# Optimization experiments

Measured on AMD Instinct MI355X. Metric: run time of the kernel, lower is better.

The kernel has to match this reference:

```python
import math
import jax
import jax.numpy as jnp
from jax import lax

D_MODEL = 1024
BATCH = 2
SEQ = 8192
DEPTH = 2

GRID_W = 64
CTX_LEN = 256
EPS = 1e-6
F32 = jnp.float32

F_GROUPS = 4
F_GROUP_DIM = D_MODEL // 16
F_WIDTH = F_GROUPS * F_GROUP_DIM
DA_HEADS = 4
DA_QK_DIM = D_MODEL // 16
DA_V_DIM = 2 * DA_QK_DIM
DA_QK_WIDTH = DA_HEADS * 2 * DA_QK_DIM
DA_WIDTH = DA_HEADS * DA_V_DIM
ATT_SCALE = DA_QK_DIM ** -0.5
QBLOCK = 128
ROPE_BASE = 10000.0
CV_WIDTH = D_MODEL // 4
CONV_TAPS = 31
POOL_WINDOWS = (2, 4, 8, 16)
P_GROUP_DIM = D_MODEL // 16
P_WIDTH = len(POOL_WINDOWS) * P_GROUP_DIM
N_BRANCH = 4
D_FF = ((8 * D_MODEL // 3 + 127) // 128) * 128
FFN_TAPS = 3

OFF_F = 0
OFF_Q = OFF_F + F_WIDTH
OFF_K = OFF_Q + DA_QK_WIDTH
OFF_V = OFF_K + DA_QK_WIDTH
OFF_C = OFF_V + DA_WIDTH
OFF_P = OFF_C + 2 * CV_WIDTH
OFF_G = OFF_P + P_WIDTH
IN_WIDTH = OFF_G + N_BRANCH * D_MODEL


def rmsnorm(x, g):
    xf = x.astype(F32)
    y = xf * lax.rsqrt(jnp.mean(xf * xf, axis=-1, keepdims=True) + EPS)
    return (y * g.astype(F32)).astype(x.dtype)


def layernorm(x, g, b):
    xf = x.astype(F32)
    mu = jnp.mean(xf, axis=-1, keepdims=True)
    var = jnp.mean(jnp.square(xf - mu), axis=-1, keepdims=True)
    return ((xf - mu) * lax.rsqrt(var + EPS) * g.astype(F32) + b.astype(F32)).astype(x.dtype)


def dwconv(x, w, b):
    taps = w.shape[0]
    pad = (taps - 1) // 2
    y = lax.conv_general_dilated(x, w[:, None, :].astype(x.dtype), (1,), [(pad, taps - 1 - pad)],
                                 dimension_numbers=('NWC', 'WIO', 'NWC'),
                                 feature_group_count=x.shape[-1])
    return y + b


def axial_tables(rows, dtype):
    nf = DA_QK_DIM // 4
    inv = ROPE_BASE ** (-jnp.arange(nf, dtype=F32) / nf)
    r = jnp.repeat(jnp.arange(rows, dtype=F32), GRID_W)
    col = jnp.tile(jnp.arange(GRID_W, dtype=F32), rows)
    ar = r[:, None] * inv
    ac = col[:, None] * inv
    sh = (rows * GRID_W, 1, 1, nf)
    return (jnp.cos(ar).reshape(sh).astype(dtype), jnp.sin(ar).reshape(sh).astype(dtype),
            jnp.cos(ac).reshape(sh).astype(dtype), jnp.sin(ac).reshape(sh).astype(dtype))


def rot_half(x, cos, sin):
    m = x.shape[-1] // 2
    x1, x2 = x[..., :m], x[..., m:]
    return jnp.concatenate([x1 * cos - x2 * sin, x2 * cos + x1 * sin], axis=-1)


def axial_rope(x, rope):
    cos_r, sin_r, cos_c, sin_c = rope
    n = x.shape[-1] // 2
    return jnp.concatenate([rot_half(x[..., :n], cos_r, sin_r), rot_half(x[..., n:], cos_c, sin_c)], axis=-1)


def diff_attention(q, k, v, lam):
    b, lq = q.shape[0], q.shape[1]
    nb = lq // QBLOCK
    qb = (q * ATT_SCALE).reshape(b, nb, QBLOCK, DA_HEADS, 2, DA_QK_DIM).swapaxes(0, 1)

    def block(qi):
        s = jnp.einsum('bqhmd,bkhmd->bhmqk', qi, k).astype(F32)
        pr = jax.nn.softmax(s, axis=-1)
        w = pr[:, :, 0] - lam * pr[:, :, 1]
        return jnp.einsum('bhqk,bkhd->bqhd', w.astype(v.dtype), v)

    o = lax.map(block, qb)
    return o.swapaxes(0, 1).reshape(b, lq, DA_HEADS, DA_V_DIM)


def fourier_mix(u):
    b, l, _ = u.shape
    ug = u.astype(F32).reshape(b, l, F_GROUPS, F_GROUP_DIM)
    y = jnp.real(jnp.fft.fft2(ug, axes=(1, 3), norm='ortho'))
    return y.reshape(b, l, F_WIDTH).astype(u.dtype)


def conformer_conv(u, dw_w, dw_b, ln_g, ln_b):
    a, gt = jnp.split(u, 2, axis=-1)
    z = a * jax.nn.sigmoid(gt)
    z = dwconv(z, dw_w, dw_b)
    z = layernorm(z, ln_g, ln_b)
    return jax.nn.silu(z)


def multiscale_pool(u, pool_w, pool_scale):
    b, l, _ = u.shape
    uf = u.astype(F32)
    csum = jnp.concatenate([jnp.zeros((b, 1, P_WIDTH), F32), jnp.cumsum(uf, axis=1)], axis=1)
    t = jnp.arange(l)
    means = []
    for g, win in enumerate(POOL_WINDOWS):
        lo = jnp.clip(t - win // 2, 0, l - 1)
        hi = jnp.clip(t + win - win // 2 - 1, 0, l - 1)
        cs = csum[..., g * P_GROUP_DIM:(g + 1) * P_GROUP_DIM]
        cnt = (hi - lo + 1).astype(F32)[None, :, None]
        means.append((cs[:, hi + 1] - cs[:, lo]) / cnt)
    d = (jnp.concatenate(means, axis=-1) - uf).astype(u.dtype)
    d = d.reshape(b, l, len(POOL_WINDOWS), P_GROUP_DIM)
    y = jnp.einsum('blgc,gcd->blgd', d, pool_w).reshape(b, l, P_WIDTH)
    return y * pool_scale


def token_mixer(p, k_ctx, v_ctx, rope, lam, lam_init, subln_g, conv_dw_w, conv_dw_b, conv_ln_g, conv_ln_b,
                pool_w, pool_scale, wo_f, wo_a, wo_c, wo_p, w_out):
    b, l, _ = p.shape
    u_f = p[..., OFF_F:OFF_Q]
    q = p[..., OFF_Q:OFF_K].reshape(b, l, DA_HEADS, 2, DA_QK_DIM)
    k = p[..., OFF_K:OFF_V].reshape(b, l, DA_HEADS, 2, DA_QK_DIM)
    v = p[..., OFF_V:OFF_C].reshape(b, l, DA_HEADS, DA_V_DIM)
    u_c = p[..., OFF_C:OFF_P]
    u_p = p[..., OFF_P:OFF_G]
    gates = jax.nn.sigmoid(p[..., OFF_G:].astype(F32)).astype(p.dtype).reshape(b, l, N_BRANCH, D_MODEL)
    if rope is None:
        keys, vals = k, v
    else:
        q = axial_rope(q, rope)
        keys = jnp.concatenate([k_ctx, axial_rope(k, rope)], axis=1)
        vals = jnp.concatenate([v_ctx, v], axis=1)
    o_a = diff_attention(q, keys, vals, lam)
    o_a = (rmsnorm(o_a, subln_g) * (1.0 - lam_init)).reshape(b, l, DA_WIDTH)
    y = (gates[:, :, 0] * (fourier_mix(u_f) @ wo_f)
         + gates[:, :, 1] * (o_a @ wo_a)
         + gates[:, :, 2] * (conformer_conv(u_c, conv_dw_w, conv_dw_b, conv_ln_g, conv_ln_b) @ wo_c)
         + gates[:, :, 3] * (multiscale_pool(u_p, pool_w, pool_scale) @ wo_p))
    return y @ w_out


def conv_ffn(h, w_up, dw_w, dw_b, w_down):
    val, gt = jnp.split(h @ w_up, 2, axis=-1)
    gt = jax.nn.gelu(dwconv(gt, dw_w, dw_b), approximate=False)
    return (val * gt) @ w_down


def setup_inputs(seed: int = 0) -> dict:
    key = jax.random.key(seed)
    ks = jax.random.split(key, 30)

    def nrm(i, shape, s):
        return jax.random.normal(ks[i], shape, F32) * s

    L, D = DEPTH, D_MODEL
    return {
        "x": nrm(0, (BATCH, SEQ, D), 1.0),
        "c": nrm(1, (BATCH, D), 1.0),
        "ctx": nrm(2, (BATCH, CTX_LEN, D), 1.0),
        "c_ctx": nrm(3, (D,), 1.0),
        "norm1_g": 1.0 + nrm(4, (L, D), 0.02),
        "norm2_g": 1.0 + nrm(5, (L, D), 0.02),
        "ada_w": nrm(6, (L, D, 6 * D), 0.5 * D ** -0.5),
        "ada_b": nrm(7, (L, 6 * D), 0.02),
        "w_in": nrm(8, (L, D, IN_WIDTH), D ** -0.5),
        "lam_q1": nrm(9, (L, DA_QK_DIM), 0.1),
        "lam_k1": nrm(10, (L, DA_QK_DIM), 0.1),
        "lam_q2": nrm(11, (L, DA_QK_DIM), 0.1),
        "lam_k2": nrm(12, (L, DA_QK_DIM), 0.1),
        "subln_g": 1.0 + nrm(13, (L, DA_V_DIM), 0.02),
        "conv_dw_w": nrm(14, (L, CONV_TAPS, CV_WIDTH), CONV_TAPS ** -0.5),
        "conv_dw_b": nrm(15, (L, CV_WIDTH), 0.02),
        "conv_ln_g": 1.0 + nrm(16, (L, CV_WIDTH), 0.02),
        "conv_ln_b": nrm(17, (L, CV_WIDTH), 0.02),
        "pool_w": nrm(18, (L, len(POOL_WINDOWS), P_GROUP_DIM, P_GROUP_DIM), P_GROUP_DIM ** -0.5),
        "pool_scale": 1.0 + nrm(19, (L, P_WIDTH), 0.02),
        "wo_f": nrm(20, (L, F_WIDTH, D), F_WIDTH ** -0.5),
        "wo_a": nrm(21, (L, DA_WIDTH, D), DA_WIDTH ** -0.5),
        "wo_c": nrm(22, (L, CV_WIDTH, D), CV_WIDTH ** -0.5),
        "wo_p": nrm(23, (L, P_WIDTH, D), P_WIDTH ** -0.5),
        "w_out": nrm(24, (L, D, D), D ** -0.5),
        "w_up": nrm(25, (L, D, 2 * D_FF), D ** -0.5),
        "ffn_dw_w": nrm(26, (L, FFN_TAPS, D_FF), FFN_TAPS ** -0.5),
        "ffn_dw_b": nrm(27, (L, D_FF), 0.02),
        "w_down": nrm(28, (L, D_FF, D), D_FF ** -0.5),
        "final_g": 1.0 + nrm(29, (D,), 0.02),
    }


def reference(x, c, ctx, c_ctx, norm1_g, norm2_g, ada_w, ada_b, w_in, lam_q1, lam_k1, lam_q2, lam_k2,
              subln_g, conv_dw_w, conv_dw_b, conv_ln_g, conv_ln_b, pool_w, pool_scale, wo_f, wo_a, wo_c,
              wo_p, w_out, w_up, ffn_dw_w, ffn_dw_b, w_down, final_g):
    b = x.shape[0]
    n_ctx = ctx.shape[1]
    rows = x.shape[1] // GRID_W
    rope = axial_tables(rows, x.dtype)
    for l in range(DEPTH):
        last = l == DEPTH - 1
        lam_init = 0.8 - 0.6 * math.exp(-0.3 * l)
        lam = (jnp.exp(jnp.sum(lam_q1[l].astype(F32) * lam_k1[l].astype(F32)))
               - jnp.exp(jnp.sum(lam_q2[l].astype(F32) * lam_k2[l].astype(F32))) + lam_init)
        mod_x = (jax.nn.silu(c) @ ada_w[l] + ada_b[l])[:, None, :]
        mod_c = (jax.nn.silu(c_ctx) @ ada_w[l] + ada_b[l])[None, None, :]
        sh1, sc1, g1, sh2, sc2, g2 = jnp.split(mod_x, 6, axis=-1)
        csh1, csc1, cg1, csh2, csc2, cg2 = jnp.split(mod_c, 6, axis=-1)

        hc = rmsnorm(ctx, norm1_g[l]) * (1.0 + csc1) + csh1
        if last:
            kv_c = hc @ w_in[l][:, OFF_K:OFF_C]
        else:
            pc = hc @ w_in[l]
            kv_c = pc[..., OFF_K:OFF_C]
        k_c = kv_c[..., :DA_QK_WIDTH].reshape(b, n_ctx, DA_HEADS, 2, DA_QK_DIM)
        v_c = kv_c[..., DA_QK_WIDTH:].reshape(b, n_ctx, DA_HEADS, DA_V_DIM)

        hx = rmsnorm(x, norm1_g[l]) * (1.0 + sc1) + sh1
        x = x + g1 * token_mixer(hx @ w_in[l], k_c, v_c, rope, lam, lam_init, subln_g[l], conv_dw_w[l],
                                 conv_dw_b[l], conv_ln_g[l], conv_ln_b[l], pool_w[l], pool_scale[l],
                                 wo_f[l], wo_a[l], wo_c[l], wo_p[l], w_out[l])
        hx2 = rmsnorm(x, norm2_g[l]) * (1.0 + sc2) + sh2
        x = x + g2 * conv_ffn(hx2, w_up[l], ffn_dw_w[l], ffn_dw_b[l], w_down[l])

        if not last:
            ctx = ctx + cg1 * token_mixer(pc, None, None, None, lam, lam_init, subln_g[l], conv_dw_w[l],
                                          conv_dw_b[l], conv_ln_g[l], conv_ln_b[l], pool_w[l], pool_scale[l],
                                          wo_f[l], wo_a[l], wo_c[l], wo_p[l], w_out[l])
            hc2 = rmsnorm(ctx, norm2_g[l]) * (1.0 + csc2) + csh2
            ctx = ctx + cg2 * conv_ffn(hc2, w_up[l], ffn_dw_w[l], ffn_dw_b[l], w_down[l])
    return rmsnorm(x, final_g)
```

## Files before the change

kernel.hip:

```cpp
#include <hip/hip_runtime.h>
#include <cstdio>
#include <cstdint>

#define LAS __attribute__((address_space(3)))
#define GAS __attribute__((address_space(1)))
typedef unsigned short bf16_t;
typedef short bf16x8 __attribute__((ext_vector_type(8)));
typedef short s16x4 __attribute__((ext_vector_type(4)));
typedef float f32x2 __attribute__((ext_vector_type(2)));
typedef float f32x4 __attribute__((ext_vector_type(4)));
typedef float f32x16 __attribute__((ext_vector_type(16)));
typedef unsigned u32x2 __attribute__((ext_vector_type(2)));
typedef unsigned u32x4 __attribute__((ext_vector_type(4)));

#ifndef ATT_V
#define ATT_V 2
#endif
#ifndef MK_N_LAUNCHES
#define MK_N_LAUNCHES 1
#endif

constexpr int DM = 1024, SEQ = 8192, NBATCH = 2, CTXL = 256;
constexpr int ML = NBATCH * SEQ;
constexpr int MC = NBATCH * CTXL;
// ... 30 lines not shown
constexpr size_t WS_END = 256 * MiB;
static_assert(WS_TW + 8192 * 8 <= WS_XC && WS_WDN + (size_t)1024 * 2816 * 2 <= WS_HX && WS_V + (size_t)MT * 512 * 2 <= WS_G && WS_G + (size_t)MT * 4096 <= WS_ACAT, "ws map 1");
static_assert(WS_ACAT + (size_t)MT * 1280 * 2 <= WS_UF && WS_UP + (size_t)MT * 256 * 2 <= WS_END && WS_GT + (size_t)MT * 2816 * 2 <= WS_H && WS_H + (size_t)MT * 2816 * 2 <= WS_END, "ws map 2");
static_assert(WS_HX + (size_t)MT * 1024 * 2 <= WS_Q && (size_t)2 * 4 * 128 * 64 * 64 * 8 <= (size_t)MT * 1024 * 2, "ws map 3");
constexpr int CW_TMO = 0, CW_CODE = 1, CW_BAR = 4096;

constexpr int RING_BYTES = 131072, LDSCTL_OFF = RING_BYTES, MISC_OFF = LDSCTL_OFF + 320, LDS_BYTES = 147456;

typedef __bf16 bf16x2_t __attribute__((ext_vector_type(2)));
__device__ __forceinline__ unsigned cvt2bf(float lo, float hi) { const f32x2 v = {lo, hi}; return __builtin_bit_cast(unsigned, __builtin_convertvector(v, bf16x2_t)); }
template <int M> __device__ __forceinline__ float swz_xor(float v) { return __int_as_float(__builtin_amdgcn_ds_swizzle(__float_as_int(v), (M << 10) | 0x1f)); }
__device__ __forceinline__ float bf2f(unsigned v) { return __uint_as_float(v << 16); }
__device__ __forceinline__ float sigm(float x) { return __builtin_amdgcn_rcpf(1.0f + __builtin_amdgcn_exp2f(x * -1.4426950408889634f)); }
__host__ __device__ __forceinline__ int in_map(int n) {
    if (n < 256) return n;
    if (n < 1280) { const int base = n < 768 ? 256 : 768, r = n - base, comp = r >> 6, p = r & 63, pp = p >> 1, e = p & 1;
        return base + comp * 64 + (pp < 16 ? 0 : 32) + (pp & 15) + 16 * e; }
    if (n < 1792) return n;
    if (n < 2304) { const int r = n - 1792; return 1792 + (r & 1) * 256 + (r >> 1); }
    return n;
}
namespace pg8 {
#define PG8_LAS __attribute__((address_space(3)))
typedef unsigned short bf16_t;
typedef short bf16x8 __attribute__((ext_vector_type(8)));
typedef float f32x4 __attribute__((ext_vector_type(4)));
typedef unsigned u32x4 __attribute__((ext_vector_type(4)));
constexpr int BM = 256, BK = 64, HALF = 128, HTB = HALF * BK * 2  , STAGE_BYTES = 8 * HTB, NXCD = 8, WGM = 8;

__host__ __device__ __forceinline__ int lds_byte(int r, int c) { const int st = (r >> 4) * 2 + (c >> 5), rr = r & 15, cc = c & 31, ob = rr * 64 + cc * 2; return st * 1024 + (ob ^ (((ob >> 9) & 1) << 5)); }
__host__ __device__ __forceinline__ void stage_rc(int b, int& R, int& C) { const int st = b / 1024, sb = b % 1024, swz = sb ^ (((sb >> 9) & 1) << 5); R = (st >> 1) * 16 + swz / 64; C = (st & 1) * 32 + (swz % 64) / 2; }
__host__ __device__ __forceinline__ int perm32(int rho) { const int n = rho >> 4, i = rho & 15; return 8 * (i >> 2) + 4 * n + (i & 3); }

struct Unit { int pm, pn; };
struct Gemm { const bf16_t* A; const bf16_t* Bt; int M, N, K; };

struct StaticOrder {
    int nM, nN, nwg, G, c;
    __host__ __device__ void init(int M, int N, int G_, int c_) { nM = M / BM; nN = N / BM; nwg = nM * nN; G = G_; c = c_; }
    __host__ __device__ bool next(int i, Unit& u) const {
        const long L = (long)i * G + c; if (L >= nwg) return false;
        int wgid = (int)L; { const int q = nwg / NXCD, r = nwg % NXCD, xcd = wgid % NXCD, off = wgid / NXCD; wgid = (xcd < r ? xcd * (q + 1) : r * (q + 1) + (xcd - r) * q) + off; }
        const int nig = WGM * nN, gid = wgid / nig, fm = gid * WGM, gsz = (nM - fm) < WGM ? (nM - fm) : WGM;
        u.pm = fm + ((wgid % nig) % gsz); u.pn = (wgid % nig) / gsz; return true;
    }
    __device__ __forceinline__ void a_ready(const Unit&) const {}
    __device__ __forceinline__ void done(const Unit&) const {}
};
__device__ __forceinline__ unsigned cvt_pk_bf16(float lo, float hi) { return cvt2bf(lo, hi); }
typedef float f32x2 __attribute__((ext_vector_type(2)));
__device__ __forceinline__ f32x2 gelu_pk(f32x2 v) {
    const f32x2 av = __builtin_elementwise_abs(v), d = av * 0.2316418882f + 1.0f;
    f32x2 t; t.x = __builtin_amdgcn_rcpf(d.x); t.y = __builtin_amdgcn_rcpf(d.y);
    f32x2 q = t * 0.5307027145f + (-0.7265760135f); q = q * t + 0.7107068705f; q = q * t + (-0.142248368f); q = q * t + 0.127414796f; q = q * t;
    const f32x2 s = (v * v) * (-0.72134752044f);
    f32x2 e; e.x = __builtin_amdgcn_exp2f(s.x); e.y = __builtin_amdgcn_exp2f(s.y);
    const f32x2 m = v * (q * e), r = v - m;
    f32x2 o; o.x = v.x < 0.f ? m.x : r.x; o.y = v.y < 0.f ? m.y : r.y; return o;
}

typedef unsigned u32x2 __attribute__((ext_vector_type(2)));
__device__ __forceinline__ u32x4 pack8(const f32x4 a, const f32x4 b) { u32x4 w; w.x = cvt_pk_bf16(a[0], a[1]); w.y = cvt_pk_bf16(a[2], a[3]); w.z = cvt_pk_bf16(b[0], b[1]); w.w = cvt_pk_bf16(b[2], b[3]); return w; }

struct EpiIn {
    static constexpr bool PERM = true, AFTER_DRAIN = false, RESCALE = false;
    bf16_t *UF, *ZG, *UP, *Q, *K, *V; unsigned char* G; const float* rope;
    __device__ __forceinline__ void operator()(const f32x4 (&acc)[2][2][4][2], const Unit& u, int wr, int wc, int fr, int fq) const {
        const int pm = u.pm, pn = u.pn; const bool lat = pm < 64; const int R0 = pm * 256;
// ... 142 lines not shown
        const int bp = (t == 4) ? 0 : (t == 12) ? 1 : 2;
        const __amdgpu_buffer_rsrc_t rs = __builtin_amdgcn_make_buffer_rsrc((void*)G, 0, MT * 4096, 0x00020000);
        const int voff = (u.pm * 256 + wr * 64 + fr) * 4096 + u.pn * 256 + wc * 32 + 8 * fq;
#pragma unroll
        for (int ai = 0; ai < 2; ++ai)
#pragma unroll
            for (int m = 0; m < 4; ++m) {
#pragma unroll
                for (int bj = 0; bj < 2; ++bj) { const int so = (ai * 128 + m * 16) * 4096 + bj * 128 + bp * 1024;
                    const u32x2 p = __builtin_bit_cast(u32x2, __builtin_amdgcn_raw_buffer_load_b64(rs, voff, so, 0)), q = __builtin_bit_cast(u32x2, __builtin_amdgcn_raw_buffer_load_b64(rs, voff, so + 1024, 0));
#pragma unroll
                    for (int n = 0; n < 2; ++n) { const unsigned pw = n ? p.y : p.x, qw = n ? q.y : q.x;
#pragma unroll
                        for (int j = 0; j < 4; ++j) acc[ai][bj][m][n][j] *= (float)((pw >> (8 * j)) & 255u) * __builtin_amdgcn_rcpf((float)((qw >> (8 * j)) & 255u)); } }
                asm volatile("" ::: "memory"); }
    }
    __device__ __forceinline__ void operator()(const f32x4 (&acc)[2][2][4][2], const Unit& u, int wr, int wc, int fr, int fq) const {
        const int row0 = u.pm * 256 + wr * 64 + fr, col0 = u.pn * 256 + wc * 32 + 8 * fq;
#pragma unroll
        for (int ai = 0; ai < 2; ++ai)
#pragma unroll
            for (int m = 0; m < 4; ++m)
#pragma unroll
                for (int bj = 0; bj < 2; ++bj) { const size_t r = (size_t)(row0 + ai * 128 + m * 16); const u32x2 p = *(const u32x2*)(G + r * 4096 + 3072 + col0 + bj * 128);
                    f32x4 o[2];
#pragma unroll
                    for (int n = 0; n < 2; ++n) { const unsigned pw = n ? p.y : p.x;
#pragma unroll
                        for (int j = 0; j < 4; ++j) o[n][j] = acc[ai][bj][m][n][j] * ((float)((pw >> (8 * j)) & 255u) * (1.0f / 255.0f)); }
                    *(u32x4*)(Y + r * 1024 + col0 + bj * 128) = pack8(o[0], o[1]); }
    }
};

template <class Epi, class Sched, bool ALIGN_EPI = false, bool SP2 = false>
__device__ __forceinline__ void gemm_phase(PG8_LAS unsigned char* lds, const Gemm g, const Sched& S, const Epi& E, const int tid) {
    const int wid = __builtin_amdgcn_readfirstlane(tid >> 6), lane = tid & 63, wr = wid >> 2, wc = wid & 3, fr = lane & 15, fq = lane >> 4;
    const int K = g.K, nt = K / BK;
    unsigned voffA[2], voffB[2];
#pragma unroll
    for (int i = 0; i < 2; ++i) { int R, C; stage_rc(tid * 16 + i * 8192, R, C); const int Rb = Epi::PERM ? ((R & ~31) + perm32(R & 31)) : R;
        voffA[i] = (unsigned)(R * K + C) * 2u; voffB[i] = (unsigned)(Rb * K + C) * 2u; }
    const size_t kstep = (size_t)(BK * 2);
    const size_t hstep = (size_t)HALF * K * 2;
    const size_t tstep = 2 * hstep;
    const unsigned ldsw = (unsigned)wid * 1024u;
    const int aoff = lds_byte(wr * 64 + fr, fq * 8), boff = lds_byte(wc * 32 + fr, fq * 8);
#define PG8_SA(b, h) (((b) * 2 + (h)) * HTB)
#define PG8_SB(b, h) ((4 + (b) * 2 + (h)) * HTB)
#define PG8_STAGE(bufoff, gbase, voff) do { _Pragma("unroll") for (int _i = 0; _i < 2; ++_i) \
        __builtin_amdgcn_global_load_lds((const unsigned*)((const char*)(gbase) + (voff)[_i]), (PG8_LAS unsigned*)(lds + (bufoff) + ldsw + _i * 8192), 16, 0, 0); } while (0)
#define PG8_LDA(dst, b, h) do { _Pragma("unroll") for (int m = 0; m < 4; ++m) _Pragma("unroll") for (int k = 0; k < 2; ++k) dst[m][k] = *(const PG8_LAS bf16x8*)(lds + PG8_SA(b, h) + aoff + m * 2048 + k * 1024); } while (0)
#define PG8_LDB(dst, b, h) do { _Pragma("unroll") for (int n = 0; n < 2; ++n) _Pragma("unroll") for (int k = 0; k < 2; ++k) dst[n][k] = *(const PG8_LAS bf16x8*)(lds + PG8_SB(b, h) + boff + n * 2048 + k * 1024); } while (0)
#define PG8_MMA(ai, bj, At, Bt) do { __builtin_amdgcn_s_setprio(1); _Pragma("unroll") for (int m = 0; m < 4; ++m) _Pragma("unroll") for (int n = 0; n < 2; ++n) _Pragma("unroll") for (int k = 0; k < 2; ++k) \
        acc[ai][bj][m][n] = __builtin_amdgcn_mfma_f32_16x16x32_bf16(Bt[n][k], At[m][k], acc[ai][bj][m][n], 0, 0, 0); __builtin_amdgcn_s_setprio(0); } while (0)
#define PG8_WAIT_V(n) asm volatile("s_waitcnt vmcnt(" #n ")" ::: "memory")
#define PG8_WAIT_L(n) asm volatile("s_waitcnt lgkmcnt(" #n ")" ::: "memory")
#define PG8_BAR __builtin_amdgcn_s_barrier()
#define PG8_SCHED __builtin_amdgcn_sched_barrier(0)
    Unit cur, nxt; int ui = 0;
    if (!S.next(0, cur)) return;
    f32x4 acc[2][2][4][2];
#pragma unroll
    for (int a = 0; a < 2; ++a)
#pragma unroll
        for (int b = 0; b < 2; ++b)
#pragma unroll
            for (int m = 0; m < 4; ++m)
#pragma unroll
                for (int n = 0; n < 2; ++n) acc[a][b][m][n] = (f32x4){0.f, 0.f, 0.f, 0.f};
    bf16x8 At[4][2], B0[2][2], B1[2][2];
    const char* cA = (const char*)g.A + (size_t)cur.pm * tstep; const char* cB = (const char*)g.Bt + (size_t)cur.pn * tstep;
    S.a_ready(cur);
    if constexpr (SP2) {
        PG8_STAGE(PG8_SB(0, 0), cB, voffB); PG8_STAGE(PG8_SB(0, 1), cB + hstep, voffB); PG8_STAGE(PG8_SA(0, 0), cA, voffA); PG8_STAGE(PG8_SA(0, 1), cA + hstep, voffA);
        if (wr == 1) PG8_BAR;
        PG8_WAIT_V(2); PG8_BAR;
        PG8_STAGE(PG8_SB(1, 0), cB + kstep, voffB); PG8_STAGE(PG8_SA(1, 0), cA + kstep, voffA); PG8_STAGE(PG8_SB(1, 1), cB + hstep + kstep, voffB);
        PG8_WAIT_V(6); PG8_BAR;
    } else {
        PG8_STAGE(PG8_SB(0, 0), cB, voffB); PG8_STAGE(PG8_SA(0, 0), cA, voffA); PG8_STAGE(PG8_SB(0, 1), cB + hstep, voffB); PG8_STAGE(PG8_SA(0, 1), cA + hstep, voffA);
        if (wr == 1) PG8_BAR;
        PG8_WAIT_V(4); PG8_BAR;
        PG8_STAGE(PG8_SB(1, 0), cB + kstep, voffB); PG8_STAGE(PG8_SA(1, 0), cA + kstep, voffA); PG8_STAGE(PG8_SB(1, 1), cB + hstep + kstep, voffB);
        PG8_WAIT_V(6); PG8_BAR;
    }
    for (;;) {
        const bool has_next = S.next(ui + 1, nxt);
        const char* nA = has_next ? (const char*)g.A + (size_t)nxt.pm * tstep : cA; const char* nB = has_next ? (const char*)g.Bt + (size_t)nxt.pn * tstep : cB;
        for (int t = 0; t < nt; t += 2) {
            if constexpr (Epi::RESCALE) { if (t == 4 || t == 12 || t == 16) E.rescale(acc, cur, t, wr, wc, fr, fq); }
            const bool last = (t == nt - 2);
            const char* a1 = cA + (size_t)(t + 1) * kstep;
            const char* a2 = last ? nA : cA + (size_t)(t + 2) * kstep; const char* b2 = last ? nB : cB + (size_t)(t + 2) * kstep;
            const char* a3 = a2 + kstep; const char* b3 = b2 + kstep;
            if (last && has_next) S.a_ready(nxt);
            if constexpr (SP2) {
            PG8_LDB(B0, 0, 0); PG8_LDB(B1, 0, 1); PG8_SCHED; PG8_LDA(At, 0, 0); PG8_STAGE(PG8_SA(1, 1), a1 + hstep, voffA);
            PG8_WAIT_V(8); PG8_WAIT_L(0); PG8_BAR; PG8_MMA(0, 0, At, B0); PG8_MMA(0, 1, At, B1); PG8_BAR; PG8_SCHED;
            PG8_LDA(At, 0, 1); PG8_STAGE(PG8_SB(0, 0), b2, voffB); PG8_STAGE(PG8_SB(0, 1), b2 + hstep, voffB); PG8_STAGE(PG8_SA(0, 0), a2, voffA);
            PG8_WAIT_V(8); PG8_WAIT_L(0); PG8_BAR; PG8_MMA(1, 0, At, B0); PG8_MMA(1, 1, At, B1); PG8_BAR; PG8_SCHED;
            PG8_LDB(B0, 1, 0); PG8_LDB(B1, 1, 1); PG8_SCHED; PG8_LDA(At, 1, 0); PG8_STAGE(PG8_SA(0, 1), a2 + hstep, voffA);
            PG8_WAIT_V(8); PG8_WAIT_L(0); PG8_BAR; PG8_MMA(0, 0, At, B0); PG8_MMA(0, 1, At, B1); PG8_BAR; PG8_SCHED;
            PG8_LDA(At, 1, 1); PG8_STAGE(PG8_SB(1, 0), b3, voffB); PG8_STAGE(PG8_SB(1, 1), b3 + hstep, voffB); PG8_STAGE(PG8_SA(1, 0), a3, voffA);
            PG8_WAIT_V(8); PG8_WAIT_L(0); PG8_BAR; PG8_MMA(1, 0, At, B0); PG8_MMA(1, 1, At, B1); PG8_BAR; PG8_SCHED;
            } else {
            PG8_LDB(B0, 0, 0); PG8_SCHED; PG8_LDA(At, 0, 0); PG8_STAGE(PG8_SA(1, 1), a1 + hstep, voffA);
            PG8_WAIT_L(8); PG8_BAR; PG8_WAIT_L(0); PG8_MMA(0, 0, At, B0); PG8_BAR; PG8_SCHED;
            PG8_LDB(B1, 0, 1); PG8_STAGE(PG8_SB(0, 0), b2, voffB);
            PG8_BAR; PG8_WAIT_L(0); PG8_MMA(0, 1, At, B1); PG8_BAR;
            PG8_LDA(At, 0, 1); PG8_STAGE(PG8_SA(0, 0), a2, voffA);
            PG8_BAR; PG8_WAIT_L(0); PG8_MMA(1, 0, At, B0); PG8_BAR; PG8_SCHED;
            PG8_STAGE(PG8_SB(0, 1), b2 + hstep, voffB);
            PG8_WAIT_V(6); PG8_BAR; PG8_MMA(1, 1, At, B1); PG8_BAR;
            PG8_LDB(B0, 1, 0); PG8_SCHED; PG8_LDA(At, 1, 0); PG8_STAGE(PG8_SA(0, 1), a2 + hstep, voffA);
            PG8_WAIT_L(8); PG8_BAR; PG8_WAIT_L(0); PG8_MMA(0, 0, At, B0); PG8_BAR; PG8_SCHED;
            PG8_LDB(B1, 1, 1); PG8_STAGE(PG8_SB(1, 0), b3, voffB);
            PG8_BAR; PG8_WAIT_L(0); PG8_MMA(0, 1, At, B1); PG8_BAR;
            PG8_LDA(At, 1, 1); PG8_STAGE(PG8_SA(1, 0), a3, voffA);
            PG8_BAR; PG8_WAIT_L(0); PG8_MMA(1, 0, At, B0); PG8_BAR; PG8_SCHED;
            PG8_STAGE(PG8_SB(1, 1), b3 + hstep, voffB);
            PG8_WAIT_V(6); PG8_BAR; PG8_MMA(1, 1, At, B1); PG8_BAR;
// ... 545 lines not shown
        transpose_item<0>(S.w_down, 1024, 0, (bf16_t*)(ws + WS_WDN), DFF, 0, 32, scr, r, lane);
    }
}

__device__ __forceinline__ void mod_phase(const float* c, const float* c_ctx, const float* ada_w, const float* ada_b, float* MOD, LAS unsigned char* lds, int vcu, int G, int tid, int wave, int lane) {
    LAS float* sil = (LAS float*)lds;
    LAS float* red = (LAS float*)(lds + 12288);
    for (int i = tid; i < 3072; i += 512) { const float v = i < 2048 ? c[i] : c_ctx[i - 2048]; sil[i] = v * sigm(v); }
    __syncthreads();
    for (int item = vcu; item < 192; item += G) {
        const int l = item / 96, n = (item % 96) * 64 + lane;
        const float* W = ada_w + (size_t)l * 1024 * 6144 + n;
        float a0 = 0.f, a1 = 0.f, a2 = 0.f;
        for (int k = wave * 128; k < wave * 128 + 128; k += 8) { float w[8];
#pragma unroll
            for (int i = 0; i < 8; ++i) w[i] = W[(size_t)(k + i) * 6144];
#pragma unroll
            for (int i = 0; i < 8; ++i) { a0 += sil[k + i] * w[i]; a1 += sil[1024 + k + i] * w[i]; a2 += sil[2048 + k + i] * w[i]; } }
        red[(wave * 3 + 0) * 64 + lane] = a0; red[(wave * 3 + 1) * 64 + lane] = a1; red[(wave * 3 + 2) * 64 + lane] = a2;
        __syncthreads();
        if (wave < 3) { float s = ada_b[l * 6144 + n];
#pragma unroll
            for (int w = 0; w < 8; ++w) s += red[(w * 3 + wave) * 64 + lane];
            MOD[(size_t)(l * 3 + wave) * 6144 + n] = s; }
        __syncthreads();
    }
}
__device__ __forceinline__ void tables_phase(float* ROPE, f32x2* TW, int gt, int NGT) {
    for (int i = gt; i < 192 * 16; i += NGT) { const int pos = i >> 4, f = i & 15; const float inv = powf(10000.0f, -(float)f / 16.0f); const float ang = (float)(pos < 128 ? pos : pos - 128) * inv;
        float s, c; sincosf(ang, &s, &c); ROPE[pos * 32 + f] = c; ROPE[pos * 32 + 16 + f] = s; }
    for (int i = gt; i < 8192; i += NGT) { float s, c; sincospif((float)i * (1.0f / 4096.0f), &s, &c); TW[i] = (f32x2){c, -s}; }
}

__device__ __forceinline__ void norm_phase(const float* src_lat, const float* src_ctx, int nrows, const float* gamma, const float* mod, int shoff, int scoff, bf16_t* HX, int gw, int NGW, int lane) {
    for (int m0 = gw; m0 < nrows; m0 += 4 * NGW) {
        f32x4 v[4][4]; float s[4];
#pragma unroll
        for (int u = 0; u < 4; ++u) { const int m = m0 + u * NGW; s[u] = 0.f;
            if (m < nrows) { const float* xr = m < ML ? src_lat + (size_t)m * DM : src_ctx + (size_t)(m - ML) * DM;
#pragma unroll
                for (int j = 0; j < 4; ++j) v[u][j] = ((const f32x4*)xr)[lane + 64 * j]; } }
#pragma unroll
        for (int u = 0; u < 4; ++u) { const int m = m0 + u * NGW; if (m < nrows) {
#pragma unroll
            for (int j = 0; j < 4; ++j) s[u] += (v[u][j].x * v[u][j].x + v[u][j].y * v[u][j].y) + (v[u][j].z * v[u][j].z + v[u][j].w * v[u][j].w);
            const float rstd = 1.0f / sqrtf(wave_sum(s[u]) * (1.0f / DM) + EPS);
            const float* md = mod + (m < SEQ ? 0 : m < ML ? 1 : 2) * 6144;
#pragma unroll
            for (int j = 0; j < 4; ++j) { const int col = 4 * lane + 256 * j;
                const f32x4 g = *(const f32x4*)(gamma + col), sc = *(const f32x4*)(md + scoff + col), sh = *(const f32x4*)(md + shoff + col);
                const f32x4 o = v[u][j] * rstd * g * (sc + 1.0f) + sh;
                u32x2 w; w.x = pk2(o.x, o.y); w.y = pk2(o.z, o.w); *(u32x2*)(HX + (size_t)m * DM + col) = w; } } }
    }
}
__device__ __forceinline__ void final_norm_phase(float* x, const float* gamma, int gw, int NGW, int lane) {
    for (int m0 = gw; m0 < ML; m0 += 4 * NGW) {
        f32x4 v[4][4];
#pragma unroll
        for (int u = 0; u < 4; ++u) { const int m = m0 + u * NGW; if (m < ML) {
#pragma unroll
            for (int j = 0; j < 4; ++j) v[u][j] = ((const f32x4*)(x + (size_t)m * DM))[lane + 64 * j]; } }
#pragma unroll
        for (int u = 0; u < 4; ++u) { const int m = m0 + u * NGW; if (m < ML) { float s = 0.f;
#pragma unroll
            for (int j = 0; j < 4; ++j) s += (v[u][j].x * v[u][j].x + v[u][j].y * v[u][j].y) + (v[u][j].z * v[u][j].z + v[u][j].w * v[u][j].w);
            const float rstd = 1.0f / sqrtf(wave_sum(s) * (1.0f / DM) + EPS);
#pragma unroll
            for (int j = 0; j < 4; ++j) { const f32x4 g = *(const f32x4*)(gamma + 4 * lane + 256 * j); ((f32x4*)(x + (size_t)m * DM))[lane + 64 * j] = v[u][j] * rstd * g; } } }
    }
}

#define SWZ(row, colB) ((row) * 256 + ((colB) ^ (((row) & 7) << 4)))
__device__ __forceinline__ int crow_(int r, int hi) { return (r & 3) + 8 * (r >> 2) + 4 * hi; }
__device__ __forceinline__ bf16x8 pack_bf8(const float* v) { u32x4 w; w.x = pk2(v[0], v[1]); w.y = pk2(v[2], v[3]); w.z = pk2(v[4], v[5]); w.w = pk2(v[6], v[7]); return __builtin_bit_cast(bf16x8, w); }
// ... 204 lines not shown
#endif
#define PH_EN(kind) ((PHASE_MASK >> (kind)) & 1)
#ifndef REP_MASK
#define REP_MASK 0
#endif
#define NREP(kind) (((REP_MASK >> (kind)) & 1) ? 2 : 1)
#define IN(k) (lo <= (k) && (k) < hi)
#define BOTH(k) (IN(k) && IN((k) + 1))
#define WSRC(S, l) WSrc S; S.w_in = PTR(8) + (size_t)(l) * 1024 * NIN; S.wo_f = PTR(20) + (size_t)(l) * 256 * 1024; S.wo_a = PTR(21) + (size_t)(l) * 512 * 1024; \
    S.wo_c = PTR(22) + (size_t)(l) * 256 * 1024; S.wo_p = PTR(23) + (size_t)(l) * 256 * 1024; S.w_out = PTR(24) + (size_t)(l) * 1024 * 1024; \
    S.w_up = PTR(25) + (size_t)(l) * 1024 * 2 * DFF; S.w_down = PTR(28) + (size_t)(l) * DFF * 1024;
#define ws WSP
#define MOD ((float*)(WSP + WS_MOD))
#define ROPE ((float*)(WSP + WS_ROPE))
#define TW ((f32x2*)(WSP + WS_TW))
#define XC ((float*)(WSP + WS_XC))
#define HX ((bf16_t*)(WSP + WS_HX))
#define FA ((f32x2*)(WSP + WS_FA))
#define Qb ((bf16_t*)(WSP + WS_Q))
#define Kb ((bf16_t*)(WSP + WS_K))
#define Vb ((bf16_t*)(WSP + WS_V))
#define Yb ((bf16_t*)(WSP + WS_Y))
#define Gb (WSP + WS_G)
#define ACAT ((bf16_t*)(WSP + WS_ACAT))
#define UF ((bf16_t*)(WSP + WS_UF))
#define ZG ((bf16_t*)(WSP + WS_ZG))
#define UP ((bf16_t*)(WSP + WS_UP))
#define GT ((bf16_t*)(WSP + WS_GT))
#define Hb ((bf16_t*)(WSP + WS_H))

    for (int rep = 0; rep < NREP(0); ++rep) if (PH_EN(0) && IN(0)) { FRESH();
        mod_phase(PTR(1), PTR(3), PTR(6), PTR(7), MOD, L, vcu, G, tid, wave, lane);
        tables_phase(ROPE, TW, vcu * 512 + tid, G * 512);
        WSRC(S0, 0); convert_A(S0, ws, scr, gw, NGW, lane); convert_B(S0, ws, scr, gw, NGW, lane);
        if (BOTH(0)) GRID_BAR();
    }
#pragma nounroll
    for (int l = 0; l < 2; ++l) {
        const int pb = 1 + 10 * l;
#define mod (MOD + l * 3 * 6144)
#define xl ((l == 0) ? PTR(0) : (const float*)OUTP)
#define xc ((l == 0) ? PTR(2) : (const float*)XC)
        const int Mact = (l == 0) ? MT : ML;
        for (int rep = 0; rep < NREP(1); ++rep) if (PH_EN(1) && IN(pb)) { FRESH(); norm_phase(xl, xc, MT, PTR(4) + l * DM, mod, 0, 1024, HX, gw, NGW, lane); if (BOTH(pb)) GRID_BAR(); }
        for (int rep = 0; rep < NREP(2); ++rep) if (PH_EN(2) && IN(pb + 1)) { FRESH();
            pg8::Gemm g{HX, (const bf16_t*)(ws + WS_WA), MT, NIN, 1024}; pg8::StaticOrder S; S.init(MT, NIN, G, bx);
            pg8::EpiIn E{UF, ZG, UP, Qb, Kb, Vb, Gb, ROPE};
            pg8::gemm_phase<pg8::EpiIn, pg8::StaticOrder, true, true>(L, g, S, E, tid);
            if (BOTH(pb + 1)) GRID_BAR();
        }
        for (int rep = 0; rep < NREP(3); ++rep) if (PH_EN(3) && IN(pb + 2)) { FRESH();
            for (int r1 = 0; r1 < ((X1REP & 1) ? 2 : 1); ++r1) if (X1M & 1) fft1_phase(UF, TW, (unsigned*)FA, L, vcu, G, tid, wave, lane);
            for (int r1 = 0; r1 < ((X1REP & 2) ? 2 : 1); ++r1) if (X1M & 2) for (int it = vcu; it < Mact / 64; it += G) conv_item(it, ZG, PTR(14) + l * 31 * 256, PTR(15) + l * 256, PTR(16) + l * 256, PTR(17) + l * 256, ACAT, L, tid, wave, lane);
            for (int r1 = 0; r1 < ((X1REP & 4) ? 2 : 1); ++r1) if (X1M & 4) pool_phase(UP, PTR(18) + l * 4 * 4096, PTR(19) + l * 256, ACAT, Mact / 64, (vcu + 248) % G, L, G, tid, wave, lane);
            if ((X1M & 8) && l == 0) for (int it = (vcu + 224) % G; it < 32; it += G) ctxdft_item(it, UF, ACAT, L, tid, wave, lane);
            WSRC(S1, 1);
            for (int r1 = 0; r1 < ((X1REP & 16) ? 2 : 1); ++r1) if (!(X1M & 16)) {} else if (l == 0) convert_A(S1, ws, scr, gw, NGW, lane); else convert_B(S1, ws, scr, gw, NGW, lane);
            if (BOTH(pb + 2)) GRID_BAR();
        }
        for (int rep = 0; rep < NREP(4); ++rep) if (PH_EN(4) && IN(pb + 3)) { FRESH();
            if (ATTM & 1) fft2_phase((const unsigned*)FA, ACAT, L, vcu, G, tid, wave, lane);
            const float lam_init = (l == 0) ? 0.2f : 0.35550906759096926f;
            const float d1 = wave_sum(PTR(9)[l * 64 + lane] * PTR(10)[l * 64 + lane]), d2 = wave_sum(PTR(11)[l * 64 + lane] * PTR(12)[l * 64 + lane]);
            const float lam = __builtin_bit_cast(float, __builtin_amdgcn_readfirstlane(__builtin_bit_cast(int, expf(d1) - expf(d2) + lam_init)));
            const int nun = 512 + (l == 0 ? 16 : 0);
            if (ATTM & 2) for (int u = vcu; u < nun; u += G) {
                int b, h, row0, nkeys;
                if (u < 512) { const int x = (u & 255) >> 5, qb = (u & 31) + 32 * (u >> 8); b = x >> 2; h = x & 3; row0 = b * SEQ + qb * 128; nkeys = KVL; }
                else { const int v = u - 512; b = v >> 3; h = (v >> 1) & 3; row0 = ML + b * CTXL + (v & 1) * 128; nkeys = CTXL; }
#if ATT_V == 2
                att2::attn_unit<0>(Qb + (size_t)row0 * 512 + h * 128,
#else
                att::attn_unit<0>(Qb + (size_t)row0 * 512 + h * 128,
#endif
                               Kb + (size_t)b * KVL * 512 + h * 128, Vb + (size_t)b * KVL * 512 + h * 128, nkeys,
                               ACAT + (size_t)row0 * KCAT + 256 + h * 128, lam, 1.0f - lam_init, PTR(13) + l * 128, (char*)lds, tid);
            }
#if defined(ATT_PROBE)
            int tid2 = tid, vcu2 = vcu; asm volatile("" : "+v"(tid2), "+s"(vcu2));
            for (int u = vcu2; u < 512; u += G) {
                const int x = (u & 255) >> 5, qb = (u & 31) + 32 * (u >> 8), b = x >> 2, h = x & 3, row0 = b * SEQ + qb * 128;
                att2::attn_unit<ATT_PROBE>(Qb + (size_t)row0 * 512 + h * 128, Kb + (size_t)b * KVL * 512 + h * 128, Vb + (size_t)b * KVL * 512 + h * 128, KVL,
                               Hb + (size_t)row0 * KCAT + 256 + h * 128, lam, 1.0f - lam_init, PTR(13) + l * 128, (char*)lds, tid2);
            }
#endif
            if (BOTH(pb + 3)) GRID_BAR();
        }
        for (int rep = 0; rep < NREP(5); ++rep) if (PH_EN(5) && IN(pb + 4)) { FRESH();
            pg8::Gemm g{ACAT, (const bf16_t*)(ws + WS_WCAT), Mact, 1024, KCAT}; pg8::StaticOrder S; S.init(Mact, 1024, G, bx);
            pg8::EpiBranch E{Gb, Yb};
            pg8::gemm_phase<pg8::EpiBranch, pg8::StaticOrder, true, true>(L, g, S, E, tid);
            if (BOTH(pb + 4)) GRID_BAR();
        }
        for (int rep = 0; rep < (l == 0 ? NREP(6) : 1); ++rep) if (PH_EN(6) && IN(pb + 5)) { FRESH();
            pg8::Gemm g{Yb, (const bf16_t*)(ws + WS_WOUT), Mact, 1024, 1024}; pg8::StaticOrder S; S.init(Mact, 1024, G, bx);
            pg8::EpiRes E{xl, xc, OUTP, XC, mod, 2048};
            pg8::gemm_phase<pg8::EpiRes, pg8::StaticOrder, true, true>(L, g, S, E, tid);
            if (BOTH(pb + 5)) GRID_BAR();
        }
        for (int rep = 0; rep < NREP(7); ++rep) if (PH_EN(7) && IN(pb + 6)) { FRESH(); norm_phase(OUTP, XC, Mact, PTR(5) + l * DM, mod, 3072, 4096, HX, gw, NGW, lane); if (BOTH(pb + 6)) GRID_BAR(); }
        for (int rep = 0; rep < NREP(8); ++rep) if (PH_EN(8) && IN(pb + 7)) { FRESH();
            pg8::Gemm g{HX, (const bf16_t*)(ws + WS_WUPG), Mact, DFF, 1024}; pg8::StaticOrder S; S.init(Mact, DFF, G, bx);
            pg8::EpiBf E{GT, DFF};
            pg8::gemm_phase<pg8::EpiBf, pg8::StaticOrder, true, true>(L, g, S, E, tid);
            if (BOTH(pb + 7)) GRID_BAR();
        }
        for (int rep = 0; rep < NREP(9); ++rep) if (PH_EN(9) && IN(pb + 8)) { FRESH();
            pg8::Gemm g{HX, (const bf16_t*)(ws + WS_WUPV), Mact, DFF, 1024}; pg8::StaticOrder S; S.init(Mact, DFF, G, bx);
            pg8::EpiVal E{GT, Hb, PTR(26) + l * 3 * DFF, PTR(27) + l * DFF};
            pg8::gemm_phase<pg8::EpiVal, pg8::StaticOrder, true, true>(L, g, S, E, tid);
            if (BOTH(pb + 8)) GRID_BAR();
        }
        if (PH_EN(10) && IN(pb + 9)) { FRESH();
            pg8::Gemm g{Hb, (const bf16_t*)(ws + WS_WDN), Mact, 1024, DFF}; pg8::StaticOrder S; S.init(Mact, 1024, G, bx);
            pg8::EpiRes E{OUTP, XC, OUTP, XC, mod, 5120};
            pg8::gemm_phase<pg8::EpiRes, pg8::StaticOrder, true, true>(L, g, S, E, tid);
            if (BOTH(pb + 9)) GRID_BAR();
        }
    }
    if (PH_EN(11) && IN(21)) { FRESH(); final_norm_phase(OUTP, PTR(29), gw, NGW, lane); }
#undef IN
#undef BOTH
#undef mod
#undef xl
#undef xc
#undef ws
#undef MOD
#undef ROPE
#undef TW
#undef XC
#undef HX
#undef FA
#undef Qb
#undef Kb
#undef Vb
#undef Yb
#undef Gb
#undef ACAT
#undef UF
#undef ZG
#undef UP
#undef GT
#undef Hb
#undef PTR
#undef OUTP
#undef WSP
}

extern "C" void kernel_launch(void* const* d_in, const int* in_sizes, int n_in, void* d_out, int out_size, void* d_ws, size_t ws_size, hipStream_t stream) {
// ... 23 lines not shown
```

Measured before the change: 2.780 ms.

## Split-K the context-row output and down-projection GEMMs into fp32 slabs

The context rows (512) of the output-projection and FFN down-projection GEMMs are pulled out of the main tiled GEMM and computed as split-K units (4 and 11 K-slices) that write fp32 partial slabs. The following norm phase reduces the slabs, applies the gated residual for the context stream, and writes XC. The aim is to spread the small context GEMM over more workgroups so it no longer becomes a tail imbalance. The cost is extra fp32 slab traffic, a serial slab reduction inside the norm pass, and reuse of the Gb buffer as scratch.

```diff
diff --git a/kernel.hip b/kernel.hip
--- a/kernel.hip
+++ b/kernel.hip
@@ -86,8 +86,8 @@
 __host__ __device__ __forceinline__ void stage_rc(int b, int& R, int& C) { const int st = b / 1024, sb = b % 1024, swz = sb ^ (((sb >> 9) & 1) << 5); R = (st >> 1) * 16 + swz / 64; C = (st & 1) * 32 + (swz % 64) / 2; }
 __host__ __device__ __forceinline__ int perm32(int rho) { const int n = rho >> 4, i = rho & 15; return 8 * (i >> 2) + 4 * n + (i & 3); }
 
-struct Unit { int pm, pn; };
-struct Gemm { const bf16_t* A; const bf16_t* Bt; int M, N, K; };
+struct Unit { int pm, pn, ko = 0, sl = 0; };
+struct Gemm { const bf16_t* A; const bf16_t* Bt; int M, N, K, ld = 0; };
 
 struct StaticOrder {
     int nM, nN, nwg, G, c;
@@ -296,10 +296,32 @@
     }
 };
 
+
+struct SplitKOrder {
+    int nsl, ksl, G, c;
+    __device__ __forceinline__ bool next(int i, Unit& u) const { const int L = i * G + c; if (L >= 8 * nsl) return false; u.pm = (L >> 2) & 1; u.pn = L & 3; u.sl = L >> 3; u.ko = u.sl * ksl; return true; }
+    __device__ __forceinline__ void a_ready(const Unit&) const {}
+    __device__ __forceinline__ void done(const Unit&) const {}
+};
+struct EpiSlab {
+    static constexpr bool PERM = false, AFTER_DRAIN = false, RESCALE = false;
+    float* slab;
+    __device__ __forceinline__ void operator()(const f32x4 (&acc)[2][2][4][2], const Unit& u, int wr, int wc, int fr, int fq) const {
+        float* o = slab + (size_t)u.sl * 512 * 1024 + (size_t)(u.pm * 256 + wr * 64 + fr) * 1024 + u.pn * 256 + wc * 32 + 4 * fq;
+#pragma unroll
+        for (int ai = 0; ai < 2; ++ai)
+#pragma unroll
+            for (int m = 0; m < 4; ++m)
+#pragma unroll
+                for (int bj = 0; bj < 2; ++bj)
+#pragma unroll
+                    for (int n = 0; n < 2; ++n) *(f32x4*)(o + (size_t)(ai * 128 + m * 16) * 1024 + bj * 128 + n * 16) = acc[ai][bj][m][n];
+    }
+};
 template <class Epi, class Sched, bool ALIGN_EPI = false, bool SP2 = false>
 __device__ __forceinline__ void gemm_phase(PG8_LAS unsigned char* lds, const Gemm g, const Sched& S, const Epi& E, const int tid) {
     const int wid = __builtin_amdgcn_readfirstlane(tid >> 6), lane = tid & 63, wr = wid >> 2, wc = wid & 3, fr = lane & 15, fq = lane >> 4;
-    const int K = g.K, nt = K / BK;
+    const int K = g.ld ? g.ld : g.K  , nt = g.K / BK;
     unsigned voffA[2], voffB[2];
 #pragma unroll
     for (int i = 0; i < 2; ++i) { int R, C; stage_rc(tid * 16 + i * 8192, R, C); const int Rb = Epi::PERM ? ((R & ~31) + perm32(R & 31)) : R;
@@ -333,7 +355,7 @@
 #pragma unroll
                 for (int n = 0; n < 2; ++n) acc[a][b][m][n] = (f32x4){0.f, 0.f, 0.f, 0.f};
     bf16x8 At[4][2], B0[2][2], B1[2][2];
-    const char* cA = (const char*)g.A + (size_t)cur.pm * tstep; const char* cB = (const char*)g.Bt + (size_t)cur.pn * tstep;
+    const char* cA = (const char*)g.A + (size_t)cur.pm * tstep + (size_t)cur.ko * 2; const char* cB = (const char*)g.Bt + (size_t)cur.pn * tstep + (size_t)cur.ko * 2;
     S.a_ready(cur);
     if constexpr (SP2) {
         PG8_STAGE(PG8_SB(0, 0), cB, voffB); PG8_STAGE(PG8_SB(0, 1), cB + hstep, voffB); PG8_STAGE(PG8_SA(0, 0), cA, voffA); PG8_STAGE(PG8_SA(0, 1), cA + hstep, voffA);
@@ -350,7 +372,7 @@
     }
     for (;;) {
         const bool has_next = S.next(ui + 1, nxt);
-        const char* nA = has_next ? (const char*)g.A + (size_t)nxt.pm * tstep : cA; const char* nB = has_next ? (const char*)g.Bt + (size_t)nxt.pn * tstep : cB;
+        const char* nA = has_next ? (const char*)g.A + (size_t)nxt.pm * tstep + (size_t)nxt.ko * 2 : cA; const char* nB = has_next ? (const char*)g.Bt + (size_t)nxt.pn * tstep + (size_t)nxt.ko * 2 : cB;
         for (int t = 0; t < nt; t += 2) {
             if constexpr (Epi::RESCALE) { if (t == 4 || t == 12 || t == 16) E.rescale(acc, cur, t, wr, wc, fr, fq); }
             const bool last = (t == nt - 2);
@@ -962,14 +984,20 @@
     for (int i = gt; i < 8192; i += NGT) { float s, c; sincospif((float)i * (1.0f / 4096.0f), &s, &c); TW[i] = (f32x2){c, -s}; }
 }
 
-__device__ __forceinline__ void norm_phase(const float* src_lat, const float* src_ctx, int nrows, const float* gamma, const float* mod, int shoff, int scoff, bf16_t* HX, int gw, int NGW, int lane) {
+__device__ __forceinline__ void norm_phase(const float* src_lat, const float* src_ctx, int nrows, const float* gamma, const float* mod, int shoff, int scoff, bf16_t* HX, int gw, int NGW, int lane,
+                                           const float* slab = nullptr, int nsl = 0, const float* cgate = nullptr, float* ctx_out = nullptr) {
     for (int m0 = gw; m0 < nrows; m0 += 4 * NGW) {
         f32x4 v[4][4]; float s[4];
 #pragma unroll
         for (int u = 0; u < 4; ++u) { const int m = m0 + u * NGW; s[u] = 0.f;
             if (m < nrows) { const float* xr = m < ML ? src_lat + (size_t)m * DM : src_ctx + (size_t)(m - ML) * DM;
 #pragma unroll
-                for (int j = 0; j < 4; ++j) v[u][j] = ((const f32x4*)xr)[lane + 64 * j]; } }
+                for (int j = 0; j < 4; ++j) v[u][j] = ((const f32x4*)xr)[lane + 64 * j];
+                if (slab && m >= ML) {
+#pragma unroll
+                    for (int j = 0; j < 4; ++j) { f32x4 a = {0.f, 0.f, 0.f, 0.f};
+                        for (int sl = 0; sl < nsl; ++sl) a += ((const f32x4*)(slab + (size_t)sl * 512 * 1024 + (size_t)(m - ML) * DM))[lane + 64 * j];
+                        v[u][j] += ((const f32x4*)cgate)[lane + 64 * j] * a; ((f32x4*)(ctx_out + (size_t)(m - ML) * DM))[lane + 64 * j] = v[u][j]; } } } }
 #pragma unroll
         for (int u = 0; u < 4; ++u) { const int m = m0 + u * NGW; if (m < nrows) {
 #pragma unroll
@@ -1240,6 +1268,7 @@
     for (int rep = 0; rep < NREP(0); ++rep) if (PH_EN(0) && IN(0)) { FRESH();
         mod_phase(PTR(1), PTR(3), PTR(6), PTR(7), MOD, L, vcu, G, tid, wave, lane);
         tables_phase(ROPE, TW, vcu * 512 + tid, G * 512);
+        for (int i = vcu * 512 + tid; i < MC * DM / 4; i += G * 512) ((f32x4*)XC)[i] = ((const f32x4*)PTR(2))[i];
         WSRC(S0, 0); convert_A(S0, ws, scr, gw, NGW, lane); convert_B(S0, ws, scr, gw, NGW, lane);
         if (BOTH(0)) GRID_BAR();
     }
@@ -1250,7 +1279,9 @@
 #define xl ((l == 0) ? PTR(0) : (const float*)OUTP)
 #define xc ((l == 0) ? PTR(2) : (const float*)XC)
         const int Mact = (l == 0) ? MT : ML;
-        for (int rep = 0; rep < NREP(1); ++rep) if (PH_EN(1) && IN(pb)) { FRESH(); norm_phase(xl, xc, MT, PTR(4) + l * DM, mod, 0, 1024, HX, gw, NGW, lane); if (BOTH(pb)) GRID_BAR(); }
+        for (int rep = 0; rep < NREP(1); ++rep) if (PH_EN(1) && IN(pb)) { FRESH(); if (l == 0) norm_phase(xl, xc, MT, PTR(4) + l * DM, mod, 0, 1024, HX, gw, NGW, lane);
+            else norm_phase(xl, xc, MT, PTR(4) + l * DM, mod, 0, 1024, HX, gw, NGW, lane, (const float*)Gb, 11, MOD + 2 * 6144 + 5120, XC);
+            if (BOTH(pb)) GRID_BAR(); }
         for (int rep = 0; rep < NREP(2); ++rep) if (PH_EN(2) && IN(pb + 1)) { FRESH();
             pg8::Gemm g{HX, (const bf16_t*)(ws + WS_WA), MT, NIN, 1024}; pg8::StaticOrder S; S.init(MT, NIN, G, bx);
             pg8::EpiIn E{UF, ZG, UP, Qb, Kb, Vb, Gb, ROPE};
@@ -1301,12 +1332,19 @@
             if (BOTH(pb + 4)) GRID_BAR();
         }
         for (int rep = 0; rep < (l == 0 ? NREP(6) : 1); ++rep) if (PH_EN(6) && IN(pb + 5)) { FRESH();
-            pg8::Gemm g{Yb, (const bf16_t*)(ws + WS_WOUT), Mact, 1024, 1024}; pg8::StaticOrder S; S.init(Mact, 1024, G, bx);
+            pg8::Gemm g{Yb, (const bf16_t*)(ws + WS_WOUT), ML, 1024, 1024}; pg8::StaticOrder S; S.init(ML, 1024, G, bx);
             pg8::EpiRes E{xl, xc, OUTP, XC, mod, 2048};
             pg8::gemm_phase<pg8::EpiRes, pg8::StaticOrder, true, true>(L, g, S, E, tid);
+            if (l == 0) {
+                pg8::Gemm gc{Yb + (size_t)ML * 1024, (const bf16_t*)(ws + WS_WOUT), MC, 1024, 256, 1024}; pg8::SplitKOrder Sc{4, 256, G, bx};
+                pg8::EpiSlab Ec{(float*)Gb};
+                pg8::gemm_phase<pg8::EpiSlab, pg8::SplitKOrder, true, true>(L, gc, Sc, Ec, tid);
+            }
             if (BOTH(pb + 5)) GRID_BAR();
         }
-        for (int rep = 0; rep < NREP(7); ++rep) if (PH_EN(7) && IN(pb + 6)) { FRESH(); norm_phase(OUTP, XC, Mact, PTR(5) + l * DM, mod, 3072, 4096, HX, gw, NGW, lane); if (BOTH(pb + 6)) GRID_BAR(); }
+        for (int rep = 0; rep < NREP(7); ++rep) if (PH_EN(7) && IN(pb + 6)) { FRESH(); if (l == 0) norm_phase(OUTP, XC, Mact, PTR(5) + l * DM, mod, 3072, 4096, HX, gw, NGW, lane, (const float*)Gb, 4, mod + 2 * 6144 + 2048, XC);
+            else norm_phase(OUTP, XC, Mact, PTR(5) + l * DM, mod, 3072, 4096, HX, gw, NGW, lane);
+            if (BOTH(pb + 6)) GRID_BAR(); }
         for (int rep = 0; rep < NREP(8); ++rep) if (PH_EN(8) && IN(pb + 7)) { FRESH();
             pg8::Gemm g{HX, (const bf16_t*)(ws + WS_WUPG), Mact, DFF, 1024}; pg8::StaticOrder S; S.init(Mact, DFF, G, bx);
             pg8::EpiBf E{GT, DFF};
@@ -1320,9 +1358,14 @@
             if (BOTH(pb + 8)) GRID_BAR();
         }
         if (PH_EN(10) && IN(pb + 9)) { FRESH();
-            pg8::Gemm g{Hb, (const bf16_t*)(ws + WS_WDN), Mact, 1024, DFF}; pg8::StaticOrder S; S.init(Mact, 1024, G, bx);
+            pg8::Gemm g{Hb, (const bf16_t*)(ws + WS_WDN), ML, 1024, DFF}; pg8::StaticOrder S; S.init(ML, 1024, G, bx);
             pg8::EpiRes E{OUTP, XC, OUTP, XC, mod, 5120};
             pg8::gemm_phase<pg8::EpiRes, pg8::StaticOrder, true, true>(L, g, S, E, tid);
+            if (l == 0) {
+                pg8::Gemm gc{Hb + (size_t)ML * DFF, (const bf16_t*)(ws + WS_WDN), MC, 1024, 256, DFF}; pg8::SplitKOrder Sc{11, 256, G, bx};
+                pg8::EpiSlab Ec{(float*)Gb};
+                pg8::gemm_phase<pg8::EpiSlab, pg8::SplitKOrder, true, true>(L, gc, Sc, Ec, tid);
+            }
             if (BOTH(pb + 9)) GRID_BAR();
         }
     }
```

Measured after the change: 2.735 ms. Within noise of the previous version (-1.6%).
